# Performance work log

Hardware: AMD Instinct MI355X
Metric: run time of the kernel (lower is better)

The kernel has to match this reference:

```python
import math
import jax, jax.numpy as jnp
from jax import lax
import numpy as np

D_MODEL = 1024
BATCH = 16
SEQ = 256
DEPTH = 2
DEC_BATCH = 4
DEC_SEQ = 1024
PAST_LEN = 256

GRID_W = 64
EPS = 1e-6
MLA_HEADS = 8
MLA_NOPE = 64
MLA_ROPE = 32
MLA_QK = MLA_NOPE + MLA_ROPE
MLA_V = 64
MLA_Q_RANK = 384
MLA_KV_RANK = 256
MLA_WIDTH = MLA_HEADS * MLA_V
ROPE_THETA = 10000.0
ATTN_BLOCK = 128
GDN_HEADS = 4
GDN_DK = 128
GDN_DV = 128
GDN_KW = GDN_HEADS * GDN_DK
GDN_VW = GDN_HEADS * GDN_DV
GDN_CHUNK = 64
CONV_W = 5
CM_GROUPS = 4
CM_CHUNK = 128
CM_WIDTH = 512
CM_GW = CM_WIDTH // CM_GROUPS
N_BRANCH = 3
BRANCH_W = 512
SPLIT_SIZES = (MLA_Q_RANK, MLA_KV_RANK, MLA_ROPE, MLA_WIDTH,
               2 * GDN_KW + GDN_VW, 2 * GDN_HEADS, 2 * GDN_HEADS, GDN_VW,
               CM_WIDTH, CM_WIDTH, CM_WIDTH, N_BRANCH * D_MODEL)
D_IN = sum(SPLIT_SIZES)


def _rms(x, g):
    xf = x.astype(jnp.float32)
    y = xf * lax.rsqrt(jnp.mean(xf * xf, axis=-1, keepdims=True) + EPS)
    return (y * g.astype(jnp.float32)).astype(x.dtype)


def _l2n(x):
    xf = x.astype(jnp.float32)
    return xf * lax.rsqrt(jnp.sum(xf * xf, axis=-1, keepdims=True) + EPS)


def _axial_rope(x, rows):
    row = jnp.repeat(jnp.arange(rows, dtype=jnp.float32), GRID_W)
    col = jnp.tile(jnp.arange(GRID_W, dtype=jnp.float32), rows)
    half = MLA_ROPE // 2
    nf = half // 2
    inv = ROPE_THETA ** (-jnp.arange(nf, dtype=jnp.float32) / nf)
    xf = x.astype(jnp.float32)

    def rot(xa, pos):
        ang = pos[:, None] * inv[None, :]
        cos = jnp.cos(ang)[:, None, :]
        sin = jnp.sin(ang)[:, None, :]
        x1, x2 = xa[..., :nf], xa[..., nf:]
        return jnp.concatenate([x1 * cos - x2 * sin, x1 * sin + x2 * cos], axis=-1)

    return jnp.concatenate([rot(xf[..., :half], row), rot(xf[..., half:], col)], axis=-1).astype(x.dtype)


def _attend(q, k, v):
    B, Tq, H, d = q.shape
    nb = Tq // ATTN_BLOCK
    qb = jnp.moveaxis(q.reshape(B, nb, ATTN_BLOCK, H, d), 1, 0)
    scale = 1.0 / math.sqrt(d)

    def one(qi):
        s = jnp.einsum('bqhd,bkhd->bhqk', qi, k).astype(jnp.float32) * scale
        pr = jax.nn.softmax(s, axis=-1)
        return jnp.einsum('bhqk,bkhd->bqhd', pr.astype(v.dtype), v)

    o = lax.map(one, qb)
    return jnp.moveaxis(o, 0, 1).reshape(B, Tq, H, v.shape[-1])


def _mla_kv(ckv_n, krope, p):
    B, T, _ = ckv_n.shape
    kv = (ckv_n @ p['w_ukv']).reshape(B, T, MLA_HEADS, MLA_NOPE + MLA_V)
    kr = jnp.broadcast_to(krope[:, :, None, :], (B, T, MLA_HEADS, MLA_ROPE))
    k = _rms(jnp.concatenate([kv[..., :MLA_NOPE], kr], axis=-1), p['k_norm'])
    return k, kv[..., MLA_NOPE:]


def _dwconv(x, w):
    return lax.conv_general_dilated(x, w[:, None, :], window_strides=(1,),
                                    padding=[(CONV_W // 2, CONV_W // 2)],
                                    dimension_numbers=('NWC', 'WIO', 'NWC'),
                                    feature_group_count=x.shape[-1])


def _gdn_chunk(q, k, v, g, beta, s0):
    B, T, H, dk = q.shape
    C = GDN_CHUNK
    N = T // C

    def blk(a):
        a = a.reshape((B, N, C, H) + a.shape[3:])
        return jnp.moveaxis(jnp.moveaxis(a, 1, 0), 3, 2)

    qc, kc, vc = blk(q * (dk ** -0.5)), blk(k), blk(v)
    gc = jnp.cumsum(blk(g), axis=-1)
    bc = blk(beta)
    kb = kc * bc[..., None]
    vb = vc * bc[..., None]
    incl = jnp.tril(jnp.ones((C, C), bool))
    strict = jnp.tril(jnp.ones((C, C), bool), -1)
    diff = gc[..., :, None] - gc[..., None, :]
    decay = jnp.where(incl, jnp.exp(jnp.where(incl, diff, 0.0)), 0.0)
    A = jnp.where(strict, jnp.einsum('nbhid,nbhjd->nbhij', kb, kc) * decay, 0.0)
    eye = jnp.eye(C, dtype=A.dtype)
    Tinv = lax.linalg.triangular_solve(A + eye, jnp.broadcast_to(eye, A.shape),
                                       left_side=True, lower=True, unit_diagonal=True)
    u = Tinv @ vb
    w = Tinv @ (kb * jnp.exp(gc)[..., None])

    def step(S, xs):
        qi, ki, ui, wi, gi, di = xs
        v_new = ui - wi @ S
        att = jnp.einsum('bhid,bhjd->bhij', qi, ki) * di
        o = (qi * jnp.exp(gi)[..., None]) @ S + att @ v_new
        gl = gi[..., -1:]
        S = S * jnp.exp(gl)[..., None] + jnp.einsum('bhcd,bhce->bhde', ki * jnp.exp(gl - gi)[..., None], v_new)
        return S, o

    S, o = lax.scan(step, s0, (qc, kc, u, w, gc, decay))
    o = jnp.moveaxis(jnp.moveaxis(o, 2, 3), 0, 1).reshape(B, T, H, v.shape[-1])
    return o, S


def _chunk_mlp(u, v, p):
    B, T, _ = u.shape
    u = jax.nn.gelu(u)
    vf = jax.nn.gelu(v).astype(jnp.float32)
    mu = jnp.mean(vf, axis=-1, keepdims=True)
    var = jnp.mean(jnp.square(vf - mu), axis=-1, keepdims=True)
    vn = ((vf - mu) * lax.rsqrt(var + EPS) * p['cm_ln_g'] + p['cm_ln_b']).astype(u.dtype)
    vr = vn.reshape(B, T // CM_CHUNK, CM_CHUNK, CM_GROUPS, CM_GW)
    sv = jnp.einsum('gpq,bnqgc->bnpgc', p['w_s'], vr) + jnp.swapaxes(p['b_s'], 0, 1)[:, :, None]
    return u * sv.reshape(B, T, CM_WIDTH)


def _layer(x, mod, p, cache=None):
    B, T, _ = x.shape
    f32 = jnp.float32
    shift, scale, gate = jnp.split(mod, 3, axis=-1)
    h = _rms(x, p['norm_g']) * (1 + scale) + shift
    proj = h @ p['w_in']
    split_pts = np.cumsum(SPLIT_SIZES)[:-1].tolist()
    (cq, ckv, krope, z_a, qkv_b, ga, gb, z_b, cu, cv, z_c, gl) = jnp.split(proj, split_pts, axis=-1)

    q = (_rms(cq, p['q_a_norm']) @ p['w_uq']).reshape(B, T, MLA_HEADS, MLA_QK)
    q = _rms(q, p['q_norm'])
    ckv_n = _rms(ckv, p['kv_a_norm'])
    k, v = _mla_kv(ckv_n, krope, p)
    if cache is None:
        o_a = _attend(q, k, v)
        s0 = jnp.zeros((B, 2, GDN_HEADS, GDN_DK, GDN_DV), f32)
    else:
        c_ckv, c_krope, s0 = cache
        rows = T // GRID_W
        q = jnp.concatenate([q[..., :MLA_NOPE], _axial_rope(q[..., MLA_NOPE:], rows)], axis=-1)
        k = jnp.concatenate([k[..., :MLA_NOPE], _axial_rope(k[..., MLA_NOPE:], rows)], axis=-1)
        kc, vc = _mla_kv(c_ckv, c_krope, p)
        o_a = _attend(q, jnp.concatenate([kc, k], axis=1), jnp.concatenate([vc, v], axis=1))
    o_a = o_a.reshape(B, T, MLA_WIDTH)

    qkv = jax.nn.silu(_dwconv(qkv_b, p['conv_w']))
    gq, gk, gv = jnp.split(qkv, [GDN_KW, 2 * GDN_KW], axis=-1)
    gq = _l2n(gq.reshape(B, T, GDN_HEADS, GDN_DK))
    gk = _l2n(gk.reshape(B, T, GDN_HEADS, GDN_DK))
    gv = gv.reshape(B, T, GDN_HEADS, GDN_DV).astype(f32)
    beta = jax.nn.sigmoid(gb.astype(f32)).reshape(B, T, 2, GDN_HEADS)
    g = -jnp.exp(p['a_log'].astype(f32)) * jax.nn.softplus(
        ga.astype(f32).reshape(B, T, 2, GDN_HEADS) + p['dt_bias'].astype(f32))
    s0 = s0.astype(f32)
    o_f, s_f = _gdn_chunk(gq, gk, gv, g[:, :, 0], beta[:, :, 0], s0[:, 0])
    fl = lambda t: jnp.flip(t, axis=1)
    o_bw, s_b = _gdn_chunk(fl(gq), fl(gk), fl(gv), fl(g[:, :, 1]), fl(beta[:, :, 1]), s0[:, 1])
    o_b = _rms(o_f + fl(o_bw), p['gdn_onorm']).astype(x.dtype).reshape(B, T, GDN_VW)

    o_c = _chunk_mlp(cu, cv, p)

    br = jnp.stack([o_a * jax.nn.silu(z_a), o_b * jax.nn.silu(z_b), o_c * jax.nn.silu(z_c)], axis=2)
    yb = jnp.einsum('btnw,nwd->btnd', br, p['w_branch'])
    gates = jax.nn.sigmoid(gl.reshape(B, T, N_BRANCH, D_MODEL))
    y = jnp.sum(gates * yb, axis=2) @ p['w_o']
    x = x + gate * y
    if cache is None:
        return x, (ckv_n, krope, jnp.stack([s_f, s_b], axis=1))
    return x, None


def setup_inputs(seed: int = 0) -> dict:
    key = jax.random.key(seed)
    ks = jax.random.split(key, 32)
    f32 = jnp.float32
    L = DEPTH

    def nrm(k, shape, s):
        return s * jax.random.normal(k, shape, f32)

    dt = jnp.exp(jax.random.uniform(ks[20], (L, 2, GDN_HEADS), f32, math.log(1e-3), math.log(1e-1)))
    return {
        'x_prompt': nrm(ks[0], (BATCH, SEQ, D_MODEL), 1.0),
        'x_sample': nrm(ks[1], (DEC_BATCH, DEC_SEQ, D_MODEL), 1.0),
        'cache_ckv': nrm(ks[2], (DEC_BATCH, DEPTH, PAST_LEN, MLA_KV_RANK), 1.0),
        'cache_krope': nrm(ks[3], (DEC_BATCH, DEPTH, PAST_LEN, MLA_ROPE), 1.0),
        'state_gdn': nrm(ks[4], (DEC_BATCH, DEPTH, 2, GDN_HEADS, GDN_DK, GDN_DV), 0.3),
        'c': nrm(ks[5], (DEC_BATCH, D_MODEL), 1.0),
        'c_ctx': nrm(ks[6], (D_MODEL,), 1.0),
        'norm_g': 1.0 + nrm(ks[7], (L, D_MODEL), 0.02),
        'w_mod': nrm(ks[8], (L, D_MODEL, 3 * D_MODEL), 0.5 * D_MODEL ** -0.5),
        'b_mod': nrm(ks[9], (L, 3 * D_MODEL), 0.02),
        'w_in': nrm(ks[10], (L, D_MODEL, D_IN), D_MODEL ** -0.5),
        'q_a_norm': 1.0 + nrm(ks[11], (L, MLA_Q_RANK), 0.02),
        'w_uq': nrm(ks[12], (L, MLA_Q_RANK, MLA_HEADS * MLA_QK), MLA_Q_RANK ** -0.5),
        'kv_a_norm': 1.0 + nrm(ks[13], (L, MLA_KV_RANK), 0.02),
        'w_ukv': nrm(ks[14], (L, MLA_KV_RANK, MLA_HEADS * (MLA_NOPE + MLA_V)), MLA_KV_RANK ** -0.5),
        'q_norm': 1.0 + nrm(ks[15], (L, MLA_QK), 0.02),
        'k_norm': 1.0 + nrm(ks[16], (L, MLA_QK), 0.02),
        'conv_w': nrm(ks[17], (L, CONV_W, 2 * GDN_KW + GDN_VW), CONV_W ** -0.5),
        'a_log': jnp.log(jax.random.uniform(ks[18], (L, 2, GDN_HEADS), f32, 1.0, 16.0)),
        'dt_bias': dt + jnp.log(-jnp.expm1(-dt)),
        'gdn_onorm': 1.0 + nrm(ks[19], (L, GDN_DV), 0.02),
        'cm_ln_g': 1.0 + nrm(ks[21], (L, CM_WIDTH), 0.02),
        'cm_ln_b': nrm(ks[22], (L, CM_WIDTH), 0.02),
        'w_s': nrm(ks[23], (L, CM_GROUPS, CM_CHUNK, CM_CHUNK), CM_CHUNK ** -0.5),
        'b_s': 1.0 + nrm(ks[24], (L, CM_GROUPS, CM_CHUNK), 0.02),
        'w_branch': nrm(ks[25], (L, N_BRANCH, BRANCH_W, D_MODEL), BRANCH_W ** -0.5),
        'w_o': nrm(ks[26], (L, D_MODEL, D_MODEL), D_MODEL ** -0.5),
    }


def reference(x_prompt, x_sample, cache_ckv, cache_krope, state_gdn, c, c_ctx, norm_g, w_mod, b_mod,
              w_in, q_a_norm, w_uq, kv_a_norm, w_ukv, q_norm, k_norm, conv_w, a_log, dt_bias,
              gdn_onorm, cm_ln_g, cm_ln_b, w_s, b_s, w_branch, w_o):
    yp = x_prompt
    ys = x_sample
    ckvs, kropes, states = [], [], []
    for l in range(DEPTH):
        p = {'norm_g': norm_g[l], 'w_in': w_in[l], 'q_a_norm': q_a_norm[l], 'w_uq': w_uq[l],
             'kv_a_norm': kv_a_norm[l], 'w_ukv': w_ukv[l], 'q_norm': q_norm[l], 'k_norm': k_norm[l],
             'conv_w': conv_w[l], 'a_log': a_log[l], 'dt_bias': dt_bias[l], 'gdn_onorm': gdn_onorm[l],
# ... rest of the reference not shown
```

## Files before the change

kernel.hip:

```cpp
#include <hip/hip_runtime.h>
#include <hip/hip_cooperative_groups.h>
#include <stdint.h>
#include <stdio.h>
namespace cg = cooperative_groups;

#ifndef COOP
#define COOP 1
#endif

typedef unsigned short bf16_t;
typedef __attribute__((ext_vector_type(8))) short bf16x8;
typedef __attribute__((ext_vector_type(4))) float f32x4;
typedef __attribute__((ext_vector_type(4))) unsigned int u32x4;
typedef __attribute__((ext_vector_type(2))) unsigned int u32x2;
#define DEV __device__ __forceinline__

#define NTOK 8192
#define DM 1024
#define DIN 7856
#define EPSF 1e-6f
#define P1W 3232
#define P2W 1536
#define BRW 1536
#define REC_EL 36864

#define OFF_CTR  0ull
#define OFF_BAR  8192ull
#define OFF_MOD  32768ull
#define OFF_GAB  (OFF_MOD + 122880ull)
#define OFF_EGL  (OFF_GAB + 524288ull)
#define OFF_WTA  (OFF_EGL + 4096ull)
#define OFF_WGL  (OFF_WTA + 9961472ull)
#define OFF_WUQ  (OFF_WGL + 6291456ull)
#define OFF_WUKV (OFF_WUQ + 589824ull)
#define OFF_WBR  (OFF_WUKV + 524288ull)
#define OFF_WO   (OFF_WBR + 3145728ull)
#define OFF_H    (OFF_WO + 2097152ull)
#define OFF_P1   (OFF_H + 16777216ull)
#define OFF_ODIR OFF_P1
#define OFF_M    (OFF_P1 + 33554432ull)
#define OFF_P2   (OFF_P1 + 52953088ull)
#define OFF_GDN  (OFF_P2 + 25165824ull)
#define OFF_Q    (OFF_GDN + 75497472ull)
#define OFF_K    (OFF_Q + 12582912ull)
#define OFF_VT   (OFF_K + 14155776ull)
#define OFF_BR   (OFF_VT + 9437184ull)
#define WS_END   (OFF_BR + 25165824ull)
#define VT_LAT_EL 2097152

#define OUT_CKV   8388608
#define OUT_KROPE 10485760
#define OUT_STATE 10747904

#define LDS_BYTES 75776
#define LDS_SMALL 73728

struct Params {
  const float* in[27];
  float* out;
  char* ws;
};
enum { I_XP = 0, I_XS, I_CCKV, I_CKR, I_SGDN, I_C, I_CCTX, I_NORMG, I_WMOD, I_BMOD, I_WIN, I_QAN, I_WUQ, I_KVAN, I_WUKV,
       I_QN, I_KN, I_CONVW, I_ALOG, I_DTB, I_ONORM, I_LNG, I_LNB, I_WS, I_BS, I_WBR, I_WO };

DEV float bf2f(bf16_t b) { return __uint_as_float(((unsigned)b) << 16); }
typedef __bf16 hwbf2 __attribute__((ext_vector_type(2)));
typedef float hwf2 __attribute__((ext_vector_type(2)));
DEV unsigned pack2(float a, float b) { hwf2 v = {a, b}; return __builtin_bit_cast(unsigned, __builtin_convertvector(v, hwbf2)); }
DEV bf16_t f2bf(float f) { return (bf16_t)(pack2(f, 0.f) & 0xffffu); }
DEV void unpack8(u32x4 v, float* f) {
  f[0] = __uint_as_float(v.x << 16); f[1] = __uint_as_float(v.x & 0xffff0000u);
  f[2] = __uint_as_float(v.y << 16); f[3] = __uint_as_float(v.y & 0xffff0000u);
  f[4] = __uint_as_float(v.z << 16); f[5] = __uint_as_float(v.z & 0xffff0000u);
  f[6] = __uint_as_float(v.w << 16); f[7] = __uint_as_float(v.w & 0xffff0000u);
}
DEV void unpack4(u32x2 v, float* f) {
  f[0] = __uint_as_float(v.x << 16); f[1] = __uint_as_float(v.x & 0xffff0000u);
  f[2] = __uint_as_float(v.y << 16); f[3] = __uint_as_float(v.y & 0xffff0000u);
}
DEV u32x4 pack8(const float* f) {
  u32x4 v; v.x = pack2(f[0], f[1]); v.y = pack2(f[2], f[3]); v.z = pack2(f[4], f[5]); v.w = pack2(f[6], f[7]); return v;
}
DEV u32x2 pack4(float a, float b, float c, float d) { u32x2 v; v.x = pack2(a, b); v.y = pack2(c, d); return v; }
DEV bf16x8 as_frag(u32x4 v) { union { u32x4 u; bf16x8 b; } x; x.u = v; return x.b; }
DEV bf16x8 frag_from(f32x4 a, f32x4 b) {
  u32x4 v; v.x = pack2(a[0], a[1]); v.y = pack2(a[2], a[3]); v.z = pack2(b[0], b[1]); v.w = pack2(b[2], b[3]); return as_frag(v);
}
DEV bf16x8 ld2(const bf16_t* p) {
  u32x2 a = *(const u32x2*)p; u32x2 b = *(const u32x2*)(p + 16);
  u32x4 v; v.x = a.x; v.y = a.y; v.z = b.x; v.w = b.y; return as_frag(v);
}
DEV float frcp(float x) { return __builtin_amdgcn_rcpf(x); }
DEV float siluf(float x) { return x * frcp(1.f + __expf(-x)); }
DEV float sigmf(float x) { return frcp(1.f + __expf(-x)); }
DEV float geluf(float x) { float u = 0.7978845608028654f * (x + 0.044715f * x * x * x); return x * frcp(1.f + __expf(-2.f * u)); }
#define MFMA(a, b, c) __builtin_amdgcn_mfma_f32_16x16x32_bf16((a), (b), (c), 0, 0, 0)

DEV int otid() { int t = threadIdx.x; asm volatile("" : "+v"(t)); return t; }
DEV int next_task(unsigned* ctr, int* sh, int n, bool precheck) {
  __syncthreads();
  if (threadIdx.x == 0) {
    int v = n;
    if (!precheck || (int)__hip_atomic_load(ctr, __ATOMIC_RELAXED, __HIP_MEMORY_SCOPE_AGENT) < n) v = (int)atomicAdd(ctr, 1u);
    *sh = v;
  }
  __syncthreads();
  return *sh;
}

#define XB_TMO      128
#define XB_XCNT(j)  (256  + 64 * (j))
#define XB_XSUB(j)  (1280 + 64 * (j))
#define XB_XGEN(j)  (2304 + 64 * (j))
#define XB_TOP      3328
#define XB_TOPGEN   3392
#define XCD_BAR_WORDS 3456
#define XB_SPIN_CAP (1u << 22)
#define LAS __attribute__((address_space(3)))
DEV unsigned xb_ld(unsigned* p) { return __hip_atomic_load(p, __ATOMIC_RELAXED, __HIP_MEMORY_SCOPE_AGENT); }
DEV unsigned xb_add(unsigned* p, unsigned v) { return __hip_atomic_fetch_add(p, v, __ATOMIC_RELAXED, __HIP_MEMORY_SCOPE_AGENT); }
DEV unsigned xb_xcc_id() { return (unsigned)__builtin_amdgcn_s_getreg((3 << 11) | 20) & 0xFu; }
#define XB_SPIN(cond, bar) do { unsigned _sp = 0; while (cond) { __builtin_amdgcn_s_sleep(1); \
    if ((++_sp & 255u) == 0u) { if (xb_ld(&(bar)[XB_TMO])) break; if (_sp > XB_SPIN_CAP) { atomicAdd(&(bar)[XB_TMO], 1u); break; } } } } while (0)
// ... 189 lines not shown
    transpose_tile(p.in[I_WBR] + (size_t)(l * 3 + n) * 512 * 1024, 1024, 0, 1024, 512, (bf16_t*)(ws + OFF_WBR) + (size_t)n * 1024 * 512, tt % 16, tt / 16, tile);
    return;
  }
  t -= 384;
  transpose_tile(p.in[I_WO] + (size_t)l * 1024 * 1024, 1024, 0, 1024, 1024, (bf16_t*)(ws + OFF_WO), t % 16, t / 16, tile);
}
DEV void mod_task(const Params& p, int t, char* lds) {
  char* ws_ = p.ws; asm volatile("" : "+s"(ws_));
  const int tid = otid();
  const int l = t / 192, n0 = (t % 192) * 16;
  float* s = (float*)lds;
  float* red = (float*)(lds + 32768);
  for (int idx = tid; idx < 5120; idx += 256) {
    int r = idx >> 10, k = idx & 1023;
    float v = (r == 0) ? p.in[I_CCTX][k] : p.in[I_C][(r - 1) * 1024 + k];
    s[idx] = v * frcp(1.f + __expf(-v));
  }
  __syncthreads();
  const int col = tid & 15, ksl = tid >> 4;
  float acc[5] = {0.f, 0.f, 0.f, 0.f, 0.f};
  const float* w = p.in[I_WMOD] + (size_t)l * 1024 * 3072 + n0 + col;
#pragma unroll 16
  for (int k = ksl * 64; k < ksl * 64 + 64; k++) {
    float wv = w[(size_t)k * 3072];
#pragma unroll
    for (int r = 0; r < 5; r++) acc[r] += s[r * 1024 + k] * wv;
  }
#pragma unroll
  for (int r = 0; r < 5; r++) red[(ksl * 5 + r) * 16 + col] = acc[r];
  __syncthreads();
  float* mod = (float*)(ws_ + OFF_MOD);
  if (tid < 80) {
    int r = tid >> 4, c = tid & 15;
    float v = p.in[I_BMOD][l * 3072 + n0 + c];
#pragma unroll
    for (int q = 0; q < 16; q++) v += red[(q * 5 + r) * 16 + c];
    mod[(l * 5 + r) * 3072 + n0 + c] = v;
  }
}

DEV void norm_task(const Params& p, int l, int t) {
  char* ws_ = p.ws; asm volatile("" : "+s"(ws_));
  const int tid = otid(), lane = tid & 63, wave = tid >> 6;
  const float* mod = (const float*)(ws_ + OFF_MOD);
  bf16_t* H = (bf16_t*)(ws_ + OFF_H);
#pragma unroll
  for (int rr = 0; rr < 2; rr++) {
    const int row = t * 8 + wave * 2 + rr;
    const float* x = xrow_ptr(p, l, row);
    const float* mr = mod + (size_t)(l * 5 + modrow(row)) * 3072;
    f32x4 v[4];
    float ss = 0.f;
#pragma unroll
    for (int i = 0; i < 4; i++) { v[i] = *(const f32x4*)(x + lane * 4 + 256 * i); ss += v[i].x * v[i].x + v[i].y * v[i].y + v[i].z * v[i].z + v[i].w * v[i].w; }
#pragma unroll
    for (int o = 32; o >= 1; o >>= 1) ss += __shfl_xor(ss, o);
    const float rstd = __builtin_amdgcn_rsqf(ss * (1.f / 1024.f) + EPSF);
#pragma unroll
    for (int i = 0; i < 4; i++) {
      const int col = lane * 4 + 256 * i;
      const f32x4 g = *(const f32x4*)(p.in[I_NORMG] + l * 1024 + col);
      const f32x4 sh = *(const f32x4*)(mr + col);
      const f32x4 sc = *(const f32x4*)(mr + 1024 + col);
      float a = v[i].x * rstd * g.x * (1.f + sc.x) + sh.x;
      float b = v[i].y * rstd * g.y * (1.f + sc.y) + sh.y;
      float c = v[i].z * rstd * g.z * (1.f + sc.z) + sh.z;
      float d = v[i].w * rstd * g.w * (1.f + sc.w) + sh.w;
      *(u32x2*)(H + (size_t)row * 1024 + col) = pack4(a, b, c, d);
    }
  }
}

DEV void projA_task(const Params& p, int l, int t, char* lds) {
  char* ws_ = p.ws; asm volatile("" : "+s"(ws_));
  const int tid = otid();
  const int nt = t / 64, mt = t % 64;
  f32x4 acc[4][4]; zero_acc<4>(acc);
  ALPlain al{(const bf16_t*)(ws_ + OFF_H) + (size_t)mt * 128 * 1024, 1024};
  gemm_core<128>(al, (const bf16_t*)(ws_ + OFF_WTA) + (size_t)nt * 128 * 1024, 1024, 1024, acc, lds);
  float* Cs = (float*)lds;
  acc_to_lds<128>(acc, Cs);
  bf16_t* P1 = (bf16_t*)(ws_ + OFF_P1);
  bf16_t* P2 = (bf16_t*)(ws_ + OFF_P2);
  float* GAB = (float*)(ws_ + OFF_GAB);
#pragma unroll
  for (int i = 0; i < 8; i++) {
    const int it = tid + 256 * i, r = it >> 4, c8 = it & 15;
    const int n = nt * 128 + c8 * 8;
    if (n >= 4784) continue;
    const int row = mt * 128 + r;
    float f[8];
    const f32x4 a = *(const f32x4*)(Cs + r * 132 + c8 * 8);
    const f32x4 b = *(const f32x4*)(Cs + r * 132 + c8 * 8 + 4);
    f[0] = a.x; f[1] = a.y; f[2] = a.z; f[3] = a.w; f[4] = b.x; f[5] = b.y; f[6] = b.z; f[7] = b.w;
    if (n >= 2720 && n < 2736) {
      *(f32x4*)(GAB + (size_t)row * 16 + (n - 2720)) = a;
      *(f32x4*)(GAB + (size_t)row * 16 + (n - 2720) + 4) = b;
      continue;
    }
    if (n >= 640 && n < 672 && row < 4096) {
      float* o = p.out + OUT_KROPE + ((size_t)((row >> 8) * 2 + l) * 256 + (row & 255)) * 32 + (n - 640);
      *(f32x4*)o = a; *(f32x4*)(o + 4) = b;
    }
    bf16_t* dst;
    if (n < 672) dst = P1 + (size_t)row * P1W + n;
    else if (n < 1184) dst = P2 + (size_t)row * P2W + (n - 672);
    else if (n < 2720) dst = P1 + (size_t)row * P1W + 672 + (n - 1184);
    else if (n < 3248) dst = P2 + (size_t)row * P2W + 512 + (n - 2736);
    else if (n < 3760) dst = P1 + (size_t)row * P1W + 2208 + (n - 3248);
    else if (n < 4272) dst = P1 + (size_t)row * P1W + 2720 + (n - 3760);
    else dst = P2 + (size_t)row * P2W + 1024 + (n - 4272);
    *(u32x4*)dst = pack8(f);
  }
}

DEV void rope32(float* r, int prow, int pcol) {
  const float inv[8] = {1.f, 0.31622776601683794f, 0.1f, 0.031622776601683794f, 0.01f, 0.0031622776601683794f, 0.001f, 0.00031622776601683794f};
#pragma unroll
  for (int i = 0; i < 8; i++) {
    float a1 = (float)prow * inv[i], a2 = (float)pcol * inv[i];
    float c1 = __cosf(a1), s1 = __sinf(a1), c2 = __cosf(a2), s2 = __sinf(a2);
    float x1 = r[i], x2 = r[8 + i];
    r[i] = x1 * c1 - x2 * s1; r[8 + i] = x1 * s1 + x2 * c1;
    float y1 = r[16 + i], y2 = r[24 + i];
    r[16 + i] = y1 * c2 - y2 * s2; r[24 + i] = y1 * s2 + y2 * c2;
  }
}
DEV void finish_qk(float* v  , int half, const float* normw  , bool do_rope, int pos, float scale, bf16_t* dst  ) {
  float ss = 0.f;
#pragma unroll
  for (int i = 0; i < 48; i++) ss += v[i] * v[i];
  ss += __shfl_xor(ss, 1);
  const float rstd = __builtin_amdgcn_rsqf(ss * (1.f / 96.f) + EPSF);
#pragma unroll
  for (int i = 0; i < 12; i++) {
    const f32x4 w = *(const f32x4*)(normw + half * 48 + i * 4);
    v[i * 4] *= rstd * w.x; v[i * 4 + 1] *= rstd * w.y; v[i * 4 + 2] *= rstd * w.z; v[i * 4 + 3] *= rstd * w.w;
  }
  if (do_rope && half == 1) rope32(v + 16, pos >> 6, pos & 63);
#pragma unroll
  for (int i = 0; i < 6; i++) {
    float f[8];
#pragma unroll
    for (int j = 0; j < 8; j++) f[j] = v[i * 8 + j] * scale;
    *(u32x4*)(dst + half * 48 + i * 8) = pack8(f);
  }
}

#define QSCALE 0.14724306f
DEV void q_task(const Params& p, int l, int t, char* lds) {
  char* ws_ = p.ws; asm volatile("" : "+s"(ws_));
  const int tid = otid();
  const int mt = t & 63, h = t >> 6;
  const bf16_t* P1 = (const bf16_t*)(ws_ + OFF_P1);
  float* rs = (float*)(lds + LDS_SMALL);
  {
    const int row = tid >> 1, half = tid & 1;
    const bf16_t* src = P1 + (size_t)(mt * 128 + row) * P1W + half * 192;
    float ss = 0.f;
#pragma unroll 12
    for (int i = 0; i < 24; i++) { float f[8]; unpack8(*(const u32x4*)(src + i * 8), f);
#pragma unroll
      for (int j = 0; j < 8; j++) ss += f[j] * f[j]; }
    ss += __shfl_xor(ss, 1);
    if (!half) rs[row] = __builtin_amdgcn_rsqf(ss * (1.f / 384.f) + EPSF);
  }
  __syncthreads();
  f32x4 acc[4][3]; zero_acc<3>(acc);
  ALScaled al{P1 + (size_t)mt * 128 * P1W, P1W, rs, p.in[I_QAN] + l * 384};
  gemm_core<96>(al, (const bf16_t*)(ws_ + OFF_WUQ) + (size_t)h * 96 * 384, 384, 384, acc, lds);
  float* Cs = (float*)lds;
  acc_to_lds<96>(acc, Cs);
  const int row = tid >> 1, half = tid & 1, grow = mt * 128 + row;
  float v[48];
#pragma unroll
  for (int i = 0; i < 48; i++) v[i] = Cs[row * 100 + half * 48 + i];
  finish_qk(v, half, p.in[I_QN] + l * 96, grow >= 4096, (grow - 4096) & 1023, QSCALE,
            (bf16_t*)(ws_ + OFF_Q) + ((size_t)grow * 8 + h) * 96);
}

DEV void kv_task(const Params& p, int l, int t, char* lds) {
  char* ws_ = p.ws; asm volatile("" : "+s"(ws_));
  const int tid = otid();
  const int h = t / 72, mt = t % 72;
  const bf16_t* P1 = (const bf16_t*)(ws_ + OFF_P1);
  float* rs = (float*)(lds + LDS_SMALL);
  f32x4 acc[4][4]; zero_acc<4>(acc);
  const bf16_t* Bt = (const bf16_t*)(ws_ + OFF_WUKV) + (size_t)h * 128 * 256;
  if (mt < 64) {
    {
      const int row = tid >> 1, half = tid & 1;
      const bf16_t* src = P1 + (size_t)(mt * 128 + row) * P1W + 384 + half * 128;
      float ss = 0.f;
// ... 260 lines not shown
      for (int m = 0; m < 16; m++) r[m] = (q + 4 * m == c) ? 1.f : 0.f;
#pragma unroll
      for (int j = 0; j < 63; j++) {
        const int mj = j >> 2;
        float t;
        switch (j & 3) {
          case 0: t = __int_as_float(__builtin_amdgcn_update_dpp(0, __float_as_int(r[mj]), 0x00, 0xF, 0xF, true)); break;
          case 1: t = __int_as_float(__builtin_amdgcn_update_dpp(0, __float_as_int(r[mj]), 0x55, 0xF, 0xF, true)); break;
          case 2: t = __int_as_float(__builtin_amdgcn_update_dpp(0, __float_as_int(r[mj]), 0xAA, 0xF, 0xF, true)); break;
          default: t = __int_as_float(__builtin_amdgcn_update_dpp(0, __float_as_int(r[mj]), 0xFF, 0xF, 0xF, true)); break;
        }
#pragma unroll
        for (int m = mj; m < 16; m++) r[m] -= Am[(q + 4 * m) * 68 + j] * t;
        if ((j & 7) == 7) asm volatile("" ::: "memory");
      }
#pragma unroll
      for (int m = 0; m < 16; m++) T[(q + 4 * m) * 68 + c] = r[m];
    }
    __syncthreads();
#pragma unroll 1
    for (int which = 0; which < 2; which++) {
      const bf16_t* srcT = which ? Kt : Vtile;
      f32x4 ac[4][2];
      zero_acc<2>(ac);
#pragma unroll
      for (int ks = 0; ks < 2; ks++) {
        float cs[8];
        unsigned short e[2][8];
#pragma unroll
        for (int s = 0; s < 8; s++) {
          const int j = ks * 32 + quad * 8 + s, tok = dir ? 63 - j : j;
          cs[s] = which ? be[j] * __expf(gc[j]) : be[j];
#pragma unroll
          for (int nf = 0; nf < 2; nf++) e[nf][s] = srcT[tok * 136 + wave * 32 + nf * 16 + l16];
        }
        bf16x8 bfr[2];
#pragma unroll
        for (int nf = 0; nf < 2; nf++) {
          u32x4 v;
          v.x = e[nf][0] | ((unsigned)e[nf][1] << 16); v.y = e[nf][2] | ((unsigned)e[nf][3] << 16);
          v.z = e[nf][4] | ((unsigned)e[nf][5] << 16); v.w = e[nf][6] | ((unsigned)e[nf][7] << 16);
          bfr[nf] = as_frag(v);
        }
#pragma unroll
        for (int mi = 0; mi < 4; mi++) {
          const float* tr = T + (mi * 16 + l16) * 68 + ks * 32 + quad * 8;
          const f32x4 t0 = *(const f32x4*)tr, t1 = *(const f32x4*)(tr + 4);
          const float tv[8] = {t0.x, t0.y, t0.z, t0.w, t1.x, t1.y, t1.z, t1.w};
          float a[8], hi[8], lo[8];
#pragma unroll
          for (int s = 0; s < 8; s++) a[s] = tv[s] * cs[s];
          const u32x4 ph = pack8(a);
          unpack8(ph, hi);
#pragma unroll
          for (int s = 0; s < 8; s++) lo[s] = a[s] - hi[s];
          const bf16x8 fh = as_frag(ph), fl = as_frag(pack8(lo));
#pragma unroll
          for (int nf = 0; nf < 2; nf++) { ac[mi][nf] = MFMA(fh, bfr[nf], ac[mi][nf]); ac[mi][nf] = MFMA(fl, bfr[nf], ac[mi][nf]); }
        }
      }
      int qs = quad, ls = l16;
      asm volatile("" : "+v"(qs), "+v"(ls));
      bf16_t* dst = rec + (which ? 0 : 28672);
      const float sg = which ? -1.f : 1.f;
#pragma unroll
      for (int mi = 0; mi < 4; mi++)
#pragma unroll
        for (int nf = 0; nf < 2; nf++)
#pragma unroll
          for (int j = 0; j < 4; j++) {
            const int ip = mi * 16 + qs * 4 + j, col = wave * 32 + nf * 16 + ls;
            dst[ip * 128 + col] = f2bf(sg * ac[mi][nf][j]);
          }
    }
    __syncthreads();
  }
}

DEV void cmlp_task(const Params& p, int l, int t, char* lds) {
  char* ws_ = p.ws; asm volatile("" : "+s"(ws_));
  const int tid = otid(), lane = tid & 63, wave = tid >> 6, l16 = lane & 15, quad = lane >> 4;
  const int wm = wave >> 1, wn = wave & 1;
  const int c = t >> 2, g = t & 3, r0 = c * 128;
  const bf16_t* P1 = (const bf16_t*)(ws_ + OFF_P1);
  const bf16_t* P2 = (const bf16_t*)(ws_ + OFF_P2);
  bf16_t* BR = (bf16_t*)(ws_ + OFF_BR);
  bf16_t* VnT = (bf16_t*)lds;
  bf16_t* Ws = VnT + 128 * 136;
  float* mu = (float*)(lds + LDS_SMALL);
  float* rstd = mu + 128;
  {
    const int row = tid >> 1, half = tid & 1;
    const bf16_t* src = P1 + (size_t)(r0 + row) * P1W + 2720 + half * 256;
    float s = 0.f, ss = 0.f;
#pragma unroll 16
    for (int i = 0; i < 32; i++) { float f[8]; unpack8(*(const u32x4*)(src + i * 8), f);
#pragma unroll
      for (int j = 0; j < 8; j++) { float y = geluf(f[j]); s += y; ss += y * y; } }
    s += __shfl_xor(s, 1); ss += __shfl_xor(ss, 1);
    const float mean = s * (1.f / 512.f), var = fmaxf(ss * (1.f / 512.f) - mean * mean, 0.f);
    if (!half) { mu[row] = mean; rstd[row] = __builtin_amdgcn_rsqf(var + EPSF); }
  }
  __syncthreads();
#pragma unroll
  for (int i = 0; i < 8; i++) {
    const int it = tid + 256 * i, q = it >> 4, c8 = it & 15;
    float f[8]; unpack8(*(const u32x4*)(P1 + (size_t)(r0 + q) * P1W + 2720 + g * 128 + c8 * 8), f);
    const float m = mu[q], rs = rstd[q];
#pragma unroll
    for (int j = 0; j < 8; j++) {
      const int cc = c8 * 8 + j;
      const float val = (geluf(f[j]) - m) * rs * p.in[I_LNG][l * 512 + g * 128 + cc] + p.in[I_LNB][l * 512 + g * 128 + cc];
      VnT[cc * 136 + q] = f2bf(val);
    }
  }
#pragma unroll
  for (int i = 0; i < 16; i++) {
    const int it = tid + 256 * i, pp = it >> 5, q4 = it & 31;
    const f32x4 w = *(const f32x4*)(p.in[I_WS] + ((size_t)(l * 4 + g) * 128 + pp) * 128 + q4 * 4);
    *(u32x2*)(Ws + pp * 136 + q4 * 4) = pack4(w.x, w.y, w.z, w.w);
  }
  __syncthreads();
  f32x4 acc[4][4]; zero_acc<4>(acc);
#pragma unroll
  for (int ks = 0; ks < 4; ks++) {
    bf16x8 a[4], b[4];
#pragma unroll
    for (int mi = 0; mi < 4; mi++) a[mi] = *(const bf16x8*)(Ws + (wm * 64 + mi * 16 + l16) * 136 + ks * 32 + quad * 8);
#pragma unroll
    for (int ni = 0; ni < 4; ni++) b[ni] = *(const bf16x8*)(VnT + (wn * 64 + ni * 16 + l16) * 136 + ks * 32 + quad * 8);
#pragma unroll
    for (int mi = 0; mi < 4; mi++)
#pragma unroll
      for (int ni = 0; ni < 4; ni++) acc[mi][ni] = MFMA(a[mi], b[ni], acc[mi][ni]);
  }
  float* Cs = (float*)lds;
  __syncthreads();
#pragma unroll
  for (int mi = 0; mi < 4; mi++)
#pragma unroll
    for (int j = 0; j < 4; j++) {
      const int pp = wm * 64 + mi * 16 + quad * 4 + j;
      const float bias = p.in[I_BS][(l * 4 + g) * 128 + pp];
#pragma unroll
      for (int ni = 0; ni < 4; ni++) Cs[pp * 132 + wn * 64 + ni * 16 + l16] = acc[mi][ni][j] + bias;
    }
  __syncthreads();
  u32x4 uu[8], zz[8];
#pragma unroll
  for (int i = 0; i < 8; i++) {
    const int it = tid + 256 * i, r = it >> 4, c8 = it & 15;
    const size_t row = (size_t)(r0 + r);
    uu[i] = *(const u32x4*)(P1 + row * P1W + 2208 + g * 128 + c8 * 8);
    zz[i] = *(const u32x4*)(P2 + row * P2W + 1024 + g * 128 + c8 * 8);
  }
#pragma unroll
  for (int i = 0; i < 8; i++) {
    const int it = tid + 256 * i, r = it >> 4, c8 = it & 15;
    float u[8], z[8], o[8];
    unpack8(uu[i], u); unpack8(zz[i], z);
    const f32x4 s0 = *(const f32x4*)(Cs + r * 132 + c8 * 8), s1 = *(const f32x4*)(Cs + r * 132 + c8 * 8 + 4);
    const float sv[8] = {s0.x, s0.y, s0.z, s0.w, s1.x, s1.y, s1.z, s1.w};
#pragma unroll
    for (int j = 0; j < 8; j++) o[j] = geluf(u[j]) * sv[j] * siluf(z[j]);
    *(u32x4*)(BR + (size_t)(r0 + r) * BRW + 1024 + g * 128 + c8 * 8) = pack8(o);
  }
}

DEV void attn_task(const Params& p, int l, int t, char* lds) {
  char* ws_ = p.ws; asm volatile("" : "+s"(ws_));
  const int tid = otid(), lane = tid & 63, wave = tid >> 6, l16 = lane & 15, quad = lane >> 4;
  int b, h, qrow0, nkt, Tk; size_t vtb;
  const bool lat = t < 256;
  if (lat) { b = t >> 6; h = (t >> 3) & 7; const int qb = t & 7; qrow0 = 4096 + b * 1024 + qb * 128; nkt = 20; Tk = 1280; vtb = VT_LAT_EL + (size_t)(b * 8 + h) * 64 * 1280; }
  else { const int tt = t - 256; b = tt >> 4; h = (tt >> 1) & 7; const int qb = tt & 1; qrow0 = b * 256 + qb * 128; nkt = 4; Tk = 256; vtb = (size_t)(b * 8 + h) * 64 * 256; }
  const bf16_t* Qg = (const bf16_t*)(ws_ + OFF_Q);
  const bf16_t* Kg = (const bf16_t*)(ws_ + OFF_K);
  const bf16_t* Vg = (const bf16_t*)(ws_ + OFF_VT) + vtb;
  bf16_t* Qs = (bf16_t*)lds;
  bf16_t* Ks = Qs + 128 * 104;
  bf16_t* Vs = Ks + 64 * 104;
#pragma unroll
  for (int i = 0; i < 6; i++) {
    const int it = tid + 256 * i, r = it / 12, cc = it % 12;
    *(u32x4*)(Qs + r * 104 + cc * 8) = *(const u32x4*)(Qg + ((size_t)(qrow0 + r) * 8 + h) * 96 + cc * 8);
  }
  __syncthreads();
  bf16x8 qf[2][3];
#pragma unroll
  for (int ni = 0; ni < 2; ni++)
#pragma unroll
    for (int ks = 0; ks < 3; ks++) qf[ni][ks] = *(const bf16x8*)(Qs + (wave * 32 + ni * 16 + l16) * 104 + ks * 32 + quad * 8);
  f32x4 o[4][2];
#pragma unroll
  for (int di = 0; di < 4; di++) { o[di][0] = f32x4{0.f, 0.f, 0.f, 0.f}; o[di][1] = f32x4{0.f, 0.f, 0.f, 0.f}; }
  float mrun[2] = {-1e30f, -1e30f}, lsum[2] = {0.f, 0.f};
  u32x4 pk[3], pv[2];
  {
    const int krow0 = lat ? (8192 + b * 256) : (b * 256);
#pragma unroll
    for (int i = 0; i < 3; i++) { const int it = tid + 256 * i, r = it / 12, cc = it % 12; pk[i] = *(const u32x4*)(Kg + ((size_t)(krow0 + r) * 8 + h) * 96 + cc * 8); }
#pragma unroll
    for (int i = 0; i < 2; i++) { const int it = tid + 256 * i, dv = it >> 3, kg = it & 7; pv[i] = *(const u32x4*)(Vg + (size_t)dv * Tk + kg * 8); }
  }
  for (int kt = 0; kt < nkt; kt++) {
    __syncthreads();
#pragma unroll
    for (int i = 0; i < 3; i++) { const int it = tid + 256 * i, r = it / 12, cc = it % 12; *(u32x4*)(Ks + r * 104 + cc * 8) = pk[i]; }
#pragma unroll
    for (int i = 0; i < 2; i++) { const int it = tid + 256 * i, dv = it >> 3, kg = it & 7; *(u32x4*)(Vs + dv * 72 + kg * 8) = pv[i]; }
    __syncthreads();
    if (kt + 1 < nkt) {
      const int kn = kt + 1;
      int krow0;
      if (lat) krow0 = (kn < 4) ? (8192 + b * 256 + kn * 64) : (4096 + b * 1024 + (kn - 4) * 64);
      else krow0 = b * 256 + kn * 64;
#pragma unroll
      for (int i = 0; i < 3; i++) { const int it = tid + 256 * i, r = it / 12, cc = it % 12; pk[i] = *(const u32x4*)(Kg + ((size_t)(krow0 + r) * 8 + h) * 96 + cc * 8); }
#pragma unroll
      for (int i = 0; i < 2; i++) { const int it = tid + 256 * i, dv = it >> 3, kg = it & 7; pv[i] = *(const u32x4*)(Vg + (size_t)dv * Tk + kn * 64 + kg * 8); }
    }
    __builtin_amdgcn_sched_barrier(0);
    f32x4 s[4][2];
#pragma unroll
    for (int mi = 0; mi < 4; mi++) { s[mi][0] = f32x4{0.f, 0.f, 0.f, 0.f}; s[mi][1] = f32x4{0.f, 0.f, 0.f, 0.f}; }
#pragma unroll
    for (int ks = 0; ks < 3; ks++)
#pragma unroll
      for (int mi = 0; mi < 4; mi++) {
        bf16x8 kf = *(const bf16x8*)(Ks + (mi * 16 + l16) * 104 + ks * 32 + quad * 8);
        s[mi][0] = MFMA(kf, qf[0][ks], s[mi][0]);
        s[mi][1] = MFMA(kf, qf[1][ks], s[mi][1]);
      }
#pragma unroll
    for (int ni = 0; ni < 2; ni++) {
      float mx = -1e30f;
// ... 191 lines not shown
  float* Cs = (float*)lds;
  acc_to_lds<128>(acc, Cs);
  bf16_t* GT = (bf16_t*)(ws_ + OFF_GDN);
#pragma unroll
  for (int i = 0; i < 8; i++) {
    const int it = tid + 256 * i, r = it >> 4, c8 = it & 15;
    const f32x4 a = *(const f32x4*)(Cs + r * 132 + c8 * 8), b = *(const f32x4*)(Cs + r * 132 + c8 * 8 + 4);
    float f[8] = {sigmf(a.x), sigmf(a.y), sigmf(a.z), sigmf(a.w), sigmf(b.x), sigmf(b.y), sigmf(b.z), sigmf(b.w)};
    *(u32x4*)(GT + (size_t)(mt * 128 + r) * 3072 + nt * 128 + c8 * 8) = pack8(f);
  }
}
DEV void d1_task(const Params& p, int l, int t, char* lds) {
  char* ws_ = p.ws; asm volatile("" : "+s"(ws_));
  const int tid = otid(), lane = tid & 63, wave = tid >> 6, l16 = lane & 15, quad = lane >> 4;
  const int wm = wave >> 1, wn = wave & 1;
  const int nt = t >> 6, mt = t & 63;
  const bf16_t* GT = (const bf16_t*)(ws_ + OFF_GDN);
  f32x4 macc[4][2]; zero_acc<2>(macc);
#pragma unroll 1
  for (int n = 0; n < 3; n++) {
    unsigned short gv[4][2][4];
#pragma unroll
    for (int mi = 0; mi < 4; mi++)
#pragma unroll
      for (int ni = 0; ni < 2; ni++)
#pragma unroll
        for (int j = 0; j < 4; j++)
          gv[mi][ni][j] = GT[(size_t)(mt * 128 + wm * 64 + mi * 16 + quad * 4 + j) * 3072 + n * 1024 + nt * 64 + wn * 32 + ni * 16 + l16];
    f32x4 y[4][2]; zero_acc<2>(y);
    ALPlain alb{(const bf16_t*)(ws_ + OFF_BR) + (size_t)mt * 128 * BRW + n * 512, BRW};
    gemm_core<64>(alb, (const bf16_t*)(ws_ + OFF_WBR) + (size_t)(n * 1024 + nt * 64) * 512, 512, 512, y, lds);
#pragma unroll
    for (int mi = 0; mi < 4; mi++)
#pragma unroll
      for (int ni = 0; ni < 2; ni++)
#pragma unroll
        for (int j = 0; j < 4; j++) macc[mi][ni][j] += bf2f(gv[mi][ni][j]) * y[mi][ni][j];
  }
  float* Cs = (float*)lds;
  acc_to_lds<64>(macc, Cs);
  bf16_t* M = (bf16_t*)(ws_ + OFF_M);
#pragma unroll
  for (int i = 0; i < 4; i++) {
    const int it = tid + 256 * i, r = it >> 3, c8 = it & 7;
    float f[8];
#pragma unroll
    for (int j = 0; j < 8; j++) f[j] = Cs[r * 68 + c8 * 8 + j];
    *(u32x4*)(M + (size_t)(mt * 128 + r) * 1024 + nt * 64 + c8 * 8) = pack8(f);
  }
}

DEV void d2_task(const Params& p, int l, int t, char* lds) {
  char* ws_ = p.ws; asm volatile("" : "+s"(ws_));
  const int tid = otid();
  const int nt = t >> 6, mt = t & 63;
  f32x4 acc[4][4]; zero_acc<4>(acc);
  ALPlain al{(const bf16_t*)(ws_ + OFF_M) + (size_t)mt * 128 * 1024, 1024};
  gemm_core<128>(al, (const bf16_t*)(ws_ + OFF_WO) + (size_t)nt * 128 * 1024, 1024, 1024, acc, lds);
  float* Cs = (float*)lds;
  acc_to_lds<128>(acc, Cs);
  const float* mod = (const float*)(ws_ + OFF_MOD);
#pragma unroll
  for (int i = 0; i < 8; i++) {
    const int it = tid + 256 * i, r = it >> 4, c8 = it & 15;
    const int row = mt * 128 + r, col = nt * 128 + c8 * 8;
    const float* x = xrow_ptr(p, l, row) + col;
    const float* gt = mod + (size_t)(l * 5 + modrow(row)) * 3072 + 2048 + col;
    const f32x4 y0 = *(const f32x4*)(Cs + r * 132 + c8 * 8), y1 = *(const f32x4*)(Cs + r * 132 + c8 * 8 + 4);
    const f32x4 x0 = *(const f32x4*)x, x1 = *(const f32x4*)(x + 4);
    const f32x4 g0 = *(const f32x4*)gt, g1 = *(const f32x4*)(gt + 4);
    float* o = p.out + (size_t)row * DM + col;
    *(f32x4*)o = f32x4{x0.x + g0.x * y0.x, x0.y + g0.y * y0.y, x0.z + g0.z * y0.z, x0.w + g0.w * y0.w};
    *(f32x4*)(o + 4) = f32x4{x1.x + g1.x * y1.x, x1.y + g1.y * y1.y, x1.z + g1.z * y1.z, x1.w + g1.w * y1.w};
  }
}

#define NPHASES 15
DEV int phase_nsub(int ph) {
  if (ph == 0) return 48 + 152;
  const int l = (ph - 1) / 7, s = (ph - 1) % 7;
  switch (s) {
    case 0: return 128 + (l == 0 ? 113 : 32);
    case 1: return 304 + (l == 0 ? 80 : 0);
    case 2: return 64 + 72 + 64 + 32;
    case 3: return 8 + 32 + 32 + 32;
    case 4: return 192 + 64 + (l == 0 ? 169 : 0);
    case 5: return 128 + (l == 0 ? 96 : 0);
    default: return 64 + (l == 0 ? 48 : 0);
  }
}
DEV void run_task(const Params& p, int ph, int x, int i, char* lds) {
  if (ph == 0) { if (i < 48) mod_task(p, i * 8 + x, lds); else convert_task(p, 0, (i - 48) * 8 + x, lds); return; }
  const int l = (ph - 1) / 7, s = (ph - 1) % 7;
  switch (s) {
    case 0:
      if (i < 128) norm_task(p, l, i * 8 + x);
      else if (l == 0) convert_task(p, 0, 1216 + (i - 128) * 8 + x, lds);
      else convert_task(p, 1, 2504 + (i - 128) * 8 + x, lds);
      break;
    case 1:
      if (i < 304) projA_task(p, l, (i >> 3) * 64 + (i & 7) * 8 + x, lds);
      else convert_task(p, 0, 2120 + (i - 304) * 8 + x, lds);
      break;
    case 2:
      if (i < 64) gdn_prep_task(p, l, i * 8 + x, lds);
      else if (i < 136) { const int j = i - 64; kv_task(p, l, (j / 9) * 72 + (j % 9) * 8 + x, lds); }
      else if (i < 200) { const int j = i - 136; q_task(p, l, (j >> 3) * 64 + (j & 7) * 8 + x, lds); }
      else cmlp_task(p, l, (i - 200) * 8 + x, lds);
      break;
    case 3:
      if (i < 8) gdn_scan_task(p, l, i * 8 + x, lds);
      else if (i < 40) attn_task(p, l, x * 32 + (i - 8), lds);
      else if (i < 72) gdn_scan_task(p, l, 64 + (i - 40) * 8 + x, lds);
      else attn_task(p, l, 256 + x * 32 + (i - 72), lds);
      break;
    case 4:
      if (i < 192) gate_task(p, l, (i >> 3) * 64 + (i & 7) * 8 + x, lds);
      else if (i < 256) onorm_task(p, l, (i - 192) * 8 + x);
      else if (i < 408) convert_task(p, 1, (i - 256) * 8 + x, lds);
      else convert_task(p, 1, 1984 + (i - 408) * 8 + x, lds);
      break;
    case 5:
      if (i < 128) d1_task(p, l, (i >> 3) * 64 + (i & 7) * 8 + x, lds);
      else convert_task(p, 1, 1216 + (i - 128) * 8 + x, lds);
      break;
    case 6:
      if (i < 64) d2_task(p, l, (i >> 3) * 64 + (i & 7) * 8 + x, lds);
      else convert_task(p, 1, 2120 + (i - 64) * 8 + x, lds);
      break;
  }
}
#ifndef REP_S
#define REP_S -1
#endif
DEV void run_phase(const Params& p, int ph, char* lds, int* sh, int myx, int rep = 0, int rank = 0, int nloc = 0) {
  unsigned* cb = (unsigned*)(p.ws + OFF_CTR) + ph * 128 + rep * 6144;
  const int n = phase_nsub(ph);
  if (nloc > 0) {
#pragma unroll 1
    for (int i = rank; i < n; i += nloc) { __syncthreads(); run_task(p, ph, myx, i, lds); }
    return;
  }
#pragma unroll 1
  for (int xo = 0; xo < 8; xo++) {
    const int x = (myx + xo) & 7;
    unsigned* c = cb + x * 16;
    int i;
    while ((i = next_task(c, sh, n, xo > 0)) < n) run_task(p, ph, x, i, lds);
  }
}

__global__ void __launch_bounds__(256, 2) k_phase(Params p, int ph) {
  __shared__ __attribute__((aligned(16))) char lds[LDS_BYTES];
  __shared__ int sh[4];
  const Params& pr = *(const Params*)__builtin_amdgcn_kernarg_segment_ptr();
  run_phase(pr, ph, lds, sh, (int)(xb_xcc_id() & 7u));
}

__global__ void __launch_bounds__(256, 2) k_mega(Params p) {
  __shared__ __attribute__((aligned(16))) char lds[LDS_BYTES];
  __shared__ __attribute__((aligned(16))) unsigned xbw[4];
  __shared__ int sh[4];
  const Params& pr = *(const Params*)__builtin_amdgcn_kernarg_segment_ptr();
  if (threadIdx.x == 0) { xbw[0] = 0u; xbw[1] = 0u; xbw[2] = 0u; xbw[3] = 0u; }
  __syncthreads();
  XcdBarrier xb = xcd_barrier_post((unsigned*)(pr.ws + OFF_BAR), (volatile LAS unsigned*)xbw);
  const int myx = (int)(xb.x & 7u);
  if (pr.out == nullptr) cg::this_grid().sync();
#pragma unroll
  for (int ph = 0; ph < NPHASES; ph++) {
    {
      const int sub = ph > 0 ? (ph - 1) % 7 : -1;
      const bool uniform = (sub == 0 || sub == 1 || sub == 4 || sub == 5 || sub == 6);
      int nloc = 0, rank = 0;
      if (ph > 0 && uniform && xbw[1] == 8u) { nloc = (int)xbw[0]; rank = (int)xbw[2]; }
      run_phase(pr, ph, lds, sh, myx, 0, rank, nloc);
    }
    if ((REP_S == 7 && ph == 0) || (REP_S >= 0 && ph > 0 && (ph - 1) % 7 == REP_S && !(REP_S == 6 && ph > 7))) run_phase(pr, ph, lds, sh, myx, 1);
    if (ph + 1 < NPHASES) xcd_barrier(xb);
  }
}

extern "C" void kernel_launch(void* const* d_in, const int* in_sizes, int n_in, void* d_out, int out_size, void* d_ws,
                              size_t ws_size, hipStream_t stream) {
  Params p{};
  for (int i = 0; i < 27; i++) p.in[i] = (const float*)d_in[i];
  p.out = (float*)d_out;
  p.ws = (char*)d_ws;
  if (ws_size < WS_END) { fprintf(stderr, "workspace too small: %zu < %llu\n", ws_size, (unsigned long long)WS_END); return; }
  (void)hipMemsetAsync(d_ws, 0, 32768, stream);
#if COOP
  static int grid_blocks = 0;
  if (!grid_blocks) {
    int dev = 0, cus = 0, per_cu = 0;
    hipGetDevice(&dev);
    hipDeviceGetAttribute(&cus, hipDeviceAttributeMultiprocessorCount, dev);
    hipOccupancyMaxActiveBlocksPerMultiprocessor(&per_cu, k_mega, 256, 0);
    if (per_cu > 2) per_cu = 2;
    if (per_cu < 1) per_cu = 1;
    grid_blocks = cus * per_cu;
  }
  void* args[] = {&p};
  hipError_t e = hipLaunchCooperativeKernel((void*)k_mega, dim3(grid_blocks), dim3(256), args, 0, stream);
// ... 6 lines not shown
```

Before: 1.365 ms.

## Move chunk-MLP and layer-1 weight conversion into the scan/attention phase

Moves the chunk-MLP tasks from phase 2 to phase 3, where they run alongside the DeltaNet scans and attention, and moves the layer-1 weight conversion tasks from phase 4 into phase 3 as well. The idea is to balance work across the grid-barrier phases so the long scan/attention phase keeps idle blocks busy. To make this safe, the chunk-MLP inputs are moved out of P1 into a separate P3 buffer, so later phases that reuse P1 do not overwrite them. This changes the workspace aliasing (OFF_M now equals P3) and depends on P3 not colliding with the buffers still live in phase 3.

```diff
diff --git a/kernel.hip b/kernel.hip
--- a/kernel.hip
+++ b/kernel.hip
@@ -19,7 +19,8 @@
 #define DM 1024
 #define DIN 7856
 #define EPSF 1e-6f
-#define P1W 3232
+#define P1W 2208
+#define P3W 1024
 #define P2W 1536
 #define BRW 1536
 #define REC_EL 36864
@@ -38,7 +39,8 @@
 #define OFF_H    (OFF_WO + 2097152ull)
 #define OFF_P1   (OFF_H + 16777216ull)
 #define OFF_ODIR OFF_P1
-#define OFF_M    (OFF_P1 + 33554432ull)
+#define OFF_P3   (OFF_P1 + 36175872ull)
+#define OFF_M    OFF_P3
 #define OFF_P2   (OFF_P1 + 52953088ull)
 #define OFF_GDN  (OFF_P2 + 25165824ull)
 #define OFF_Q    (OFF_GDN + 75497472ull)
@@ -394,6 +396,7 @@
   acc_to_lds<128>(acc, Cs);
   bf16_t* P1 = (bf16_t*)(ws_ + OFF_P1);
   bf16_t* P2 = (bf16_t*)(ws_ + OFF_P2);
+  bf16_t* P3 = (bf16_t*)(ws_ + OFF_P3);
   float* GAB = (float*)(ws_ + OFF_GAB);
 #pragma unroll
   for (int i = 0; i < 8; i++) {
@@ -419,8 +422,8 @@
     else if (n < 1184) dst = P2 + (size_t)row * P2W + (n - 672);
     else if (n < 2720) dst = P1 + (size_t)row * P1W + 672 + (n - 1184);
     else if (n < 3248) dst = P2 + (size_t)row * P2W + 512 + (n - 2736);
-    else if (n < 3760) dst = P1 + (size_t)row * P1W + 2208 + (n - 3248);
-    else if (n < 4272) dst = P1 + (size_t)row * P1W + 2720 + (n - 3760);
+    else if (n < 3760) dst = P3 + (size_t)row * P3W + (n - 3248);
+    else if (n < 4272) dst = P3 + (size_t)row * P3W + 512 + (n - 3760);
     else dst = P2 + (size_t)row * P2W + 1024 + (n - 4272);
     *(u32x4*)dst = pack8(f);
   }
@@ -847,7 +850,7 @@
   const int tid = otid(), lane = tid & 63, wave = tid >> 6, l16 = lane & 15, quad = lane >> 4;
   const int wm = wave >> 1, wn = wave & 1;
   const int c = t >> 2, g = t & 3, r0 = c * 128;
-  const bf16_t* P1 = (const bf16_t*)(ws_ + OFF_P1);
+  const bf16_t* P3 = (const bf16_t*)(ws_ + OFF_P3);
   const bf16_t* P2 = (const bf16_t*)(ws_ + OFF_P2);
   bf16_t* BR = (bf16_t*)(ws_ + OFF_BR);
   bf16_t* VnT = (bf16_t*)lds;
@@ -856,7 +859,7 @@
   float* rstd = mu + 128;
   {
     const int row = tid >> 1, half = tid & 1;
-    const bf16_t* src = P1 + (size_t)(r0 + row) * P1W + 2720 + half * 256;
+    const bf16_t* src = P3 + (size_t)(r0 + row) * P3W + 512 + half * 256;
     float s = 0.f, ss = 0.f;
 #pragma unroll 16
     for (int i = 0; i < 32; i++) { float f[8]; unpack8(*(const u32x4*)(src + i * 8), f);
@@ -870,7 +873,7 @@
 #pragma unroll
   for (int i = 0; i < 8; i++) {
     const int it = tid + 256 * i, q = it >> 4, c8 = it & 15;
-    float f[8]; unpack8(*(const u32x4*)(P1 + (size_t)(r0 + q) * P1W + 2720 + g * 128 + c8 * 8), f);
+    float f[8]; unpack8(*(const u32x4*)(P3 + (size_t)(r0 + q) * P3W + 512 + g * 128 + c8 * 8), f);
     const float m = mu[q], rs = rstd[q];
 #pragma unroll
     for (int j = 0; j < 8; j++) {
@@ -916,7 +919,7 @@
   for (int i = 0; i < 8; i++) {
     const int it = tid + 256 * i, r = it >> 4, c8 = it & 15;
     const size_t row = (size_t)(r0 + r);
-    uu[i] = *(const u32x4*)(P1 + row * P1W + 2208 + g * 128 + c8 * 8);
+    uu[i] = *(const u32x4*)(P3 + row * P3W + g * 128 + c8 * 8);
     zz[i] = *(const u32x4*)(P2 + row * P2W + 1024 + g * 128 + c8 * 8);
   }
 #pragma unroll
@@ -1274,9 +1277,9 @@
   switch (s) {
     case 0: return 128 + (l == 0 ? 113 : 32);
     case 1: return 304 + (l == 0 ? 80 : 0);
-    case 2: return 64 + 72 + 64 + 32;
-    case 3: return 8 + 32 + 32 + 32;
-    case 4: return 192 + 64 + (l == 0 ? 169 : 0);
+    case 2: return 64 + 72 + 64;
+    case 3: return 8 + 32 + 32 + 32 + 32 + (l == 0 ? 169 : 0);
+    case 4: return 192 + 64;
     case 5: return 128 + (l == 0 ? 96 : 0);
     default: return 64 + (l == 0 ? 48 : 0);
   }
@@ -1297,20 +1300,20 @@
     case 2:
       if (i < 64) gdn_prep_task(p, l, i * 8 + x, lds);
       else if (i < 136) { const int j = i - 64; kv_task(p, l, (j / 9) * 72 + (j % 9) * 8 + x, lds); }
-      else if (i < 200) { const int j = i - 136; q_task(p, l, (j >> 3) * 64 + (j & 7) * 8 + x, lds); }
-      else cmlp_task(p, l, (i - 200) * 8 + x, lds);
+      else { const int j = i - 136; q_task(p, l, (j >> 3) * 64 + (j & 7) * 8 + x, lds); }
       break;
     case 3:
       if (i < 8) gdn_scan_task(p, l, i * 8 + x, lds);
       else if (i < 40) attn_task(p, l, x * 32 + (i - 8), lds);
       else if (i < 72) gdn_scan_task(p, l, 64 + (i - 40) * 8 + x, lds);
-      else attn_task(p, l, 256 + x * 32 + (i - 72), lds);
+      else if (i < 104) attn_task(p, l, 256 + x * 32 + (i - 72), lds);
+      else if (i < 136) cmlp_task(p, l, (i - 104) * 8 + x, lds);
+      else if (i < 288) convert_task(p, 1, (i - 136) * 8 + x, lds);
+      else convert_task(p, 1, 1984 + (i - 288) * 8 + x, lds);
       break;
     case 4:
       if (i < 192) gate_task(p, l, (i >> 3) * 64 + (i & 7) * 8 + x, lds);
-      else if (i < 256) onorm_task(p, l, (i - 192) * 8 + x);
-      else if (i < 408) convert_task(p, 1, (i - 256) * 8 + x, lds);
-      else convert_task(p, 1, 1984 + (i - 408) * 8 + x, lds);
+      else onorm_task(p, l, (i - 192) * 8 + x);
       break;
     case 5:
       if (i < 128) d1_task(p, l, (i >> 3) * 64 + (i & 7) * 8 + x, lds);
```

After: 1.350 ms. Within noise of the previous version (-1.1%).
